# Kernel tuning notes

Measured on AMD Instinct MI355X. Metric: run time of the kernel, lower is better.

The kernel has to match this reference:

```python
import jax, jax.numpy as jnp
from jax import lax
import numpy as np


D_MODEL = 1024
BATCH = 4
SEQ = 8192
DEPTH = 2
DEC_BATCH = 1
DEC_SEQ = 16384

GRID_W = 64
HEAD_DIM = 64
NA_HEADS = 8
NA_KH_MAX = 8
NA_KW = 16
MLA_HEADS = 8
MLA_Q_RANK = 384
MLA_KV_RANK = 256
MLA_NOPE = 64
MLA_ROPE = 32
MLA_V = 64
MLA_THETA = 10000.0
GQA_Q_HEADS = 16
GQA_KV_HEADS = 4
WINDOW = 128
ROPE_THETA = 500000.0
ROT_DIM = HEAD_DIM // 4
D_FF = 2816
CONV_W = 3
BLOCK_Q = 128
ALPHA = (2 * DEPTH) ** 0.25
BETA = (8 * DEPTH) ** -0.25
NORM_EPS = 1e-5
NA_WIDTH = NA_HEADS * HEAD_DIM
L0_IN = 3 * NA_WIDTH + MLA_Q_RANK + MLA_KV_RANK + MLA_ROPE
L1_IN = (GQA_Q_HEADS + 2 * GQA_KV_HEADS) * HEAD_DIM


def layer_norm(x, g, b):
    xf = x.astype(jnp.float32)
    mu = jnp.mean(xf, axis=-1, keepdims=True)
    xc = xf - mu
    var = jnp.mean(xc * xc, axis=-1, keepdims=True)
    y = xc * lax.rsqrt(var + NORM_EPS)
    return (y * g.astype(jnp.float32) + b.astype(jnp.float32)).astype(x.dtype)


def rms_norm(x, g):
    xf = x.astype(jnp.float32)
    y = xf * lax.rsqrt(jnp.mean(xf * xf, axis=-1, keepdims=True) + NORM_EPS)
    return (y * g.astype(jnp.float32)).astype(x.dtype)


def rope(x, theta, rot_dim):
    S = x.shape[1]
    half = rot_dim // 2
    inv = 1.0 / (theta ** (jnp.arange(0, rot_dim, 2, dtype=jnp.float32) / rot_dim))
    ang = jnp.arange(S, dtype=jnp.float32)[:, None] * inv[None, :]
    cos = jnp.cos(ang)[None, :, None, :]
    sin = jnp.sin(ang)[None, :, None, :]
    xr = x[..., :rot_dim].astype(jnp.float32)
    x1, x2 = xr[..., :half], xr[..., half:]
    rot = jnp.concatenate([x1 * cos - x2 * sin, x2 * cos + x1 * sin], axis=-1)
    return jnp.concatenate([rot.astype(x.dtype), x[..., rot_dim:]], axis=-1)


def neighbourhood_attention(q, k, v, rpb):
    B, S, H, dh = q.shape
    rows = S // GRID_W
    kh = min(NA_KH_MAX, rows)
    n = kh * NA_KW
    col = jnp.arange(GRID_W)
    cs = jnp.clip(col - NA_KW // 2, 0, GRID_W - NA_KW)
    key_cols = cs[:, None] + jnp.arange(NA_KW)[None, :]
    dc = jnp.broadcast_to((key_cols - col[:, None])[:, None, :], (GRID_W, kh, NA_KW))
    scale = dh ** -0.5

    def one_row(args):
        q_r, r = args
        rs = jnp.clip(r - kh // 2, 0, rows - kh)
        key_rows = rs + jnp.arange(kh)
        idx = (key_rows[None, :, None] * GRID_W + key_cols[:, None, :]).reshape(GRID_W, n)
        dr = jnp.broadcast_to((key_rows - r)[None, :, None], (GRID_W, kh, NA_KW))
        bias = rpb[:, dr + NA_KH_MAX - 1, dc + NA_KW - 1].reshape(H, GRID_W, n)
        k_g = k[:, idx]
        v_g = v[:, idx]
        s = jnp.einsum('bqhd,bqnhd->bhqn', q_r, k_g).astype(jnp.float32) * scale
        s = s + bias.astype(jnp.float32)[None]
        p = jax.nn.softmax(s, axis=-1).astype(v.dtype)
        return jnp.einsum('bhqn,bqnhd->bqhd', p, v_g)

    q_rows = q.reshape(B, rows, GRID_W, H, dh).transpose(1, 0, 2, 3, 4)
    out = lax.map(one_row, (q_rows, jnp.arange(rows)))
    return out.transpose(1, 0, 2, 3, 4).reshape(B, S, H * dh)


def mla_attention(q_nope, q_rope, k_nope, k_rope, v):
    B, S, H, _ = q_nope.shape
    nb = S // BLOCK_Q
    scale = (MLA_NOPE + MLA_ROPE) ** -0.5

    def blk(args):
        qn, qr = args
        s = jnp.einsum('bqhd,bkhd->bhqk', qn, k_nope) + jnp.einsum('bqhr,bkr->bhqk', qr, k_rope)
        p = jax.nn.softmax(s.astype(jnp.float32) * scale, axis=-1).astype(v.dtype)
        return jnp.einsum('bhqk,bkhd->bqhd', p, v)

    def to_blocks(t):
        return t.reshape(B, nb, BLOCK_Q, *t.shape[2:]).swapaxes(0, 1)

    out = lax.map(blk, (to_blocks(q_nope), to_blocks(q_rope)))
    return out.swapaxes(0, 1).reshape(B, S, H * MLA_V)


def window_gqa_sink(q, k, v, sinks):
    B, S, Hq, dh = q.shape
    Hkv = k.shape[2]
    G = Hq // Hkv
    nb = S // BLOCK_Q
    pad = ((0, 0), (BLOCK_Q, BLOCK_Q), (0, 0), (0, 0))
    kp = jnp.pad(k, pad).reshape(B, nb + 2, BLOCK_Q, Hkv, dh)
    vp = jnp.pad(v, pad).reshape(B, nb + 2, BLOCK_Q, Hkv, dh)
    kb = jnp.concatenate([kp[:, :-2], kp[:, 1:-1], kp[:, 2:]], axis=2)
    vb = jnp.concatenate([vp[:, :-2], vp[:, 1:-1], vp[:, 2:]], axis=2)
    qb = q.reshape(B, nb, BLOCK_Q, Hkv, G, dh)
    s = jnp.einsum('bnqkgd,bnjkd->bnkgqj', qb, kb).astype(jnp.float32) * (dh ** -0.5)
    blk = jnp.arange(nb)[:, None, None]
    qpos = blk * BLOCK_Q + jnp.arange(BLOCK_Q)[None, :, None]
    kpos = (blk - 1) * BLOCK_Q + jnp.arange(3 * BLOCK_Q)[None, None, :]
    valid = (jnp.abs(qpos - kpos) <= WINDOW) & (kpos >= 0) & (kpos < S)
    s = jnp.where(valid[None, :, None, None], s, -jnp.inf)
    sink = sinks.astype(jnp.float32).reshape(1, 1, Hkv, G, 1, 1)
    m = jnp.maximum(jnp.max(s, axis=-1, keepdims=True), sink)
    p = jnp.exp(s - m)
    p = (p / (jnp.sum(p, axis=-1, keepdims=True) + jnp.exp(sink - m))).astype(v.dtype)
    out = jnp.einsum('bnkgqj,bnjkd->bnqkgd', p, vb)
    return out.reshape(B, S, Hq * dh)


def even_layer(x, w_in, rpb, g_qn, w_q_up, g_kvn, w_kv_up, w_out, ln_g, ln_b):
    B, S, _ = x.shape
    h = x @ w_in
    sizes = [NA_WIDTH, NA_WIDTH, NA_WIDTH, MLA_Q_RANK, MLA_KV_RANK]
    splits = [int(c) for c in np.cumsum(sizes)]
    qa, ka, va, q_lat, kv_lat, k_r = jnp.split(h, splits, axis=-1)
    shp = (B, S, NA_HEADS, HEAD_DIM)
    a_out = neighbourhood_attention(qa.reshape(shp), ka.reshape(shp), va.reshape(shp), rpb)
    qm = (rms_norm(q_lat, g_qn) @ w_q_up).reshape(B, S, MLA_HEADS, MLA_NOPE + MLA_ROPE)
    q_nope = qm[..., :MLA_NOPE]
    q_rope = rope(qm[..., MLA_NOPE:], MLA_THETA, MLA_ROPE)
    kvm = (rms_norm(kv_lat, g_kvn) @ w_kv_up).reshape(B, S, MLA_HEADS, MLA_NOPE + MLA_V)
    k_nope, v_m = kvm[..., :MLA_NOPE], kvm[..., MLA_NOPE:]
    k_rope = rope(k_r[:, :, None, :], MLA_THETA, MLA_ROPE)[:, :, 0]
    b_out = mla_attention(q_nope, q_rope, k_nope, k_rope, v_m)
    mix = jnp.concatenate([a_out, b_out], axis=-1) @ w_out
    return layer_norm(ALPHA * x + mix, ln_g, ln_b)


def odd_layer(x, w_in, sinks, w_out, ln_g, ln_b):
    B, S, _ = x.shape
    h = x @ w_in
    qw = GQA_Q_HEADS * HEAD_DIM
    kw = GQA_KV_HEADS * HEAD_DIM
    q, k, v = jnp.split(h, [qw, qw + kw], axis=-1)
    q = rope(q.reshape(B, S, GQA_Q_HEADS, HEAD_DIM), ROPE_THETA, ROT_DIM)
    k = rope(k.reshape(B, S, GQA_KV_HEADS, HEAD_DIM), ROPE_THETA, ROT_DIM)
    v = v.reshape(B, S, GQA_KV_HEADS, HEAD_DIM)
    mix = window_gqa_sink(q, k, v, sinks) @ w_out
    return layer_norm(ALPHA * x + mix, ln_g, ln_b)


def channel_block(x, w_up, conv_w, conv_b, w_down, ln_g, ln_b):
    S = x.shape[1]
    h = x @ w_up
    hp = jnp.pad(h, ((0, 0), (CONV_W // 2, CONV_W // 2), (0, 0)))
    h = sum(hp[:, j:j + S] * conv_w[j] for j in range(CONV_W)) + conv_b
    gate, val = jnp.split(h, 2, axis=-1)
    y = (jax.nn.gelu(gate, approximate=False) * val) @ w_down
    return layer_norm(ALPHA * x + y, ln_g, ln_b)


def encoder(x, even_params, odd_params, ffn_params):
    for layer in range(DEPTH):
        if layer % 2 == 0:
            x = even_layer(x, *even_params)
        else:
            x = odd_layer(x, *odd_params)
        x = channel_block(x, *ffn_params[layer])
    return x


def setup_inputs(seed: int = 0) -> dict:
    key = jax.random.key(seed)
    ks = iter(jax.random.split(key, 40))

    def nrm(shape, scale):
        return jax.random.normal(next(ks), shape, jnp.float32) * scale

    def gain(n):
        return 1.0 + nrm((n,), 0.01)

    d = D_MODEL
    inp = {}
    inp['x_prompt'] = nrm((BATCH, SEQ, d), 1.0)
    inp['x_sample'] = nrm((DEC_BATCH, DEC_SEQ, d), 1.0)
    inp['l0_w_in'] = nrm((d, L0_IN), d ** -0.5)
    inp['l0_rpb'] = nrm((NA_HEADS, 2 * NA_KH_MAX - 1, 2 * NA_KW - 1), 0.1)
    inp['l0_g_q_norm'] = gain(MLA_Q_RANK)
    inp['l0_w_q_up'] = nrm((MLA_Q_RANK, MLA_HEADS * (MLA_NOPE + MLA_ROPE)), MLA_Q_RANK ** -0.5)
    inp['l0_g_kv_norm'] = gain(MLA_KV_RANK)
    inp['l0_w_kv_up'] = nrm((MLA_KV_RANK, MLA_HEADS * (MLA_NOPE + MLA_V)), MLA_KV_RANK ** -0.5)
    inp['l0_w_out'] = nrm((NA_WIDTH + MLA_HEADS * MLA_V, d), BETA * (NA_WIDTH + MLA_HEADS * MLA_V) ** -0.5)
    inp['l0_ln1_g'] = gain(d)
    inp['l0_ln1_b'] = nrm((d,), 0.01)
    inp['l0_ffn_w_up'] = nrm((d, 2 * D_FF), d ** -0.5)
    inp['l0_ffn_conv_w'] = nrm((CONV_W, 2 * D_FF), CONV_W ** -0.5)
    inp['l0_ffn_conv_b'] = nrm((2 * D_FF,), 0.01)
    inp['l0_ffn_w_down'] = nrm((D_FF, d), BETA * D_FF ** -0.5)
    inp['l0_ln2_g'] = gain(d)
    inp['l0_ln2_b'] = nrm((d,), 0.01)
    inp['l1_w_in'] = nrm((d, L1_IN), d ** -0.5)
    inp['l1_sinks'] = nrm((GQA_Q_HEADS,), 1.0)
    inp['l1_w_out'] = nrm((GQA_Q_HEADS * HEAD_DIM, d), BETA * (GQA_Q_HEADS * HEAD_DIM) ** -0.5)
    inp['l1_ln1_g'] = gain(d)
    inp['l1_ln1_b'] = nrm((d,), 0.01)
    inp['l1_ffn_w_up'] = nrm((d, 2 * D_FF), d ** -0.5)
    inp['l1_ffn_conv_w'] = nrm((CONV_W, 2 * D_FF), CONV_W ** -0.5)
    inp['l1_ffn_conv_b'] = nrm((2 * D_FF,), 0.01)
    inp['l1_ffn_w_down'] = nrm((D_FF, d), BETA * D_FF ** -0.5)
    inp['l1_ln2_g'] = gain(d)
    inp['l1_ln2_b'] = nrm((d,), 0.01)
    return inp


def reference(x_prompt, x_sample,
              l0_w_in, l0_rpb, l0_g_q_norm, l0_w_q_up, l0_g_kv_norm, l0_w_kv_up, l0_w_out,
              l0_ln1_g, l0_ln1_b, l0_ffn_w_up, l0_ffn_conv_w, l0_ffn_conv_b, l0_ffn_w_down,
              l0_ln2_g, l0_ln2_b,
              l1_w_in, l1_sinks, l1_w_out, l1_ln1_g, l1_ln1_b,
              l1_ffn_w_up, l1_ffn_conv_w, l1_ffn_conv_b, l1_ffn_w_down, l1_ln2_g, l1_ln2_b):
    even_params = (l0_w_in, l0_rpb, l0_g_q_norm, l0_w_q_up, l0_g_kv_norm, l0_w_kv_up,
                   l0_w_out, l0_ln1_g, l0_ln1_b)
    odd_params = (l1_w_in, l1_sinks, l1_w_out, l1_ln1_g, l1_ln1_b)
    ffn_params = [
        (l0_ffn_w_up, l0_ffn_conv_w, l0_ffn_conv_b, l0_ffn_w_down, l0_ln2_g, l0_ln2_b),
        (l1_ffn_w_up, l1_ffn_conv_w, l1_ffn_conv_b, l1_ffn_w_down, l1_ln2_g, l1_ln2_b),
    ]
    y_prompt = encoder(x_prompt, even_params, odd_params, ffn_params)
    y_sample = encoder(x_sample, even_params, odd_params, ffn_params)
    return (y_prompt, y_sample)
```

## Files before the change

kernel.hip:

```cpp
#include <hip/hip_runtime.h>
#include <hip/hip_cooperative_groups.h>
#include <cstdio>
namespace cg = cooperative_groups;

#ifndef PROBE_MASK
#define PROBE_MASK 0x0
#endif
#ifndef PROBE_SYNCS
#define PROBE_SYNCS 0
#endif
#ifndef MEGA
#define MEGA 1
#endif

typedef _Float16 hf;
typedef _Float16 h8 __attribute__((ext_vector_type(8)));
typedef _Float16 h4 __attribute__((ext_vector_type(4)));
typedef float f4 __attribute__((ext_vector_type(4)));
typedef float f16v __attribute__((ext_vector_type(16)));
#define MFMA32(a, b, c) __builtin_amdgcn_mfma_f32_32x32x16_f16((a), (b), (c), 0, 0, 0)
#define MFMA16(a, b, c) __builtin_amdgcn_mfma_f32_16x16x32_f16((a), (b), (c), 0, 0, 0)
#define DI __device__ __forceinline__
#define LAS __attribute__((address_space(3)))

constexpr int NT = 512;
constexpr int T = 49152;
constexpr int TP = 32768;
constexpr int DM = 1024;
constexpr int DFF = 2816;
constexpr float LOG2E = 1.4426950408889634f;
constexpr float ALPHA = 1.4142135623730951f;
constexpr float EPS = 1e-5f;
constexpr float NEG_BIG = -1e30f;

constexpr size_t SZ_WIN0 = (size_t)2304 * 1024 * 2, SZ_WQUP = (size_t)768 * 384 * 2, SZ_WKVUP = (size_t)1024 * 256 * 2,
                 SZ_WOUT = (size_t)1024 * 1024 * 2, SZ_WUP = (size_t)5632 * 1024 * 2, SZ_WDN = (size_t)1024 * 2816 * 2,
                 SZ_WIN1 = (size_t)1536 * 1024 * 2;
constexpr size_t OFF_WIN0 = 0, OFF_WQUP = OFF_WIN0 + SZ_WIN0, OFF_WKVUP = OFF_WQUP + SZ_WQUP, OFF_WOUT0 = OFF_WKVUP + SZ_WKVUP,
                 OFF_WUP0 = OFF_WOUT0 + SZ_WOUT, OFF_WDN0 = OFF_WUP0 + SZ_WUP, OFF_WIN1 = OFF_WDN0 + SZ_WDN, OFF_WOUT1 = OFF_WIN1 + SZ_WIN1,
                 OFF_WUP1 = OFF_WOUT1 + SZ_WOUT, OFF_WDN1 = OFF_WUP1 + SZ_WUP, OFF_ROPEM = OFF_WDN1 + SZ_WDN;
constexpr size_t SZ_ROPEM = (size_t)16384 * 16 * 4 * 2, SZ_ROPEG = (size_t)16384 * 8 * 4 * 2;
constexpr size_t OFF_ROPEG = OFF_ROPEM + SZ_ROPEM, OFF_SS = OFF_ROPEG + SZ_ROPEG, SZ_SS = (size_t)T * 8 * 4;
constexpr size_t OFF_R1 = OFF_SS + SZ_SS, SZ_R1 = (size_t)T * 1024 * 2;
constexpr size_t OFF_R2 = OFF_R1 + SZ_R1, SZ_R2 = (size_t)T * 1024 * 2;
constexpr size_t OFF_R3 = OFF_R2 + SZ_R2, SZ_R3 = (size_t)T * 2816 * 2;
constexpr size_t OFF_BAR = OFF_R3 + SZ_R3;
constexpr size_t WS_END = OFF_BAR + 16384;
constexpr size_t OFF_XH = OFF_R1, OFF_QM = OFF_R1;
constexpr size_t OFF_AO = OFF_R2, OFF_QL = OFF_R2, OFF_KVL = OFF_R2 + (size_t)T * 384 * 2;
constexpr size_t OFF_U = OFF_R3;
constexpr size_t OFF_QA = OFF_R3, OFF_KA = OFF_QA + (size_t)T * 512 * 2, OFF_VAT = OFF_KA + (size_t)T * 512 * 2, OFF_KN = OFF_VAT + (size_t)T * 512 * 2,
                 OFF_VMT = OFF_KN + (size_t)T * 512 * 2, OFF_KR = OFF_VMT + (size_t)T * 512 * 2;
constexpr size_t OFF_Q1 = OFF_R3, OFF_K1 = OFF_Q1 + (size_t)T * 1024 * 2, OFF_V1T = OFF_K1 + (size_t)T * 256 * 2;
static_assert(OFF_KR + (size_t)T * 32 * 2 <= WS_END, "L0 attention buffers overflow R3");
static_assert(OFF_V1T + (size_t)T * 256 * 2 <= WS_END, "L1 attention buffers overflow R3");

constexpr int CST = 132;
constexpr int LDS_BYTES = 256 * CST * 4;
constexpr int LDS_CW = LDS_BYTES + 16;
constexpr int LDS_TOTAL = LDS_CW + 4096;

struct Params {
    const float* in[28];
    float* out;
    char* ws;
};

DI void seq_of(int t, int& s0, int& L) { if (t < TP) { s0 = t & ~8191; L = 8192; } else { s0 = TP; L = 16384; } }
DI const float* xrow(const Params& p, int t) { return t < TP ? p.in[0] + (size_t)t * DM : p.in[1] + (size_t)(t - TP) * DM; }
DI h8 cvt8(f4 a, f4 b, float s) { h8 v; v[0] = (hf)(a[0] * s); v[1] = (hf)(a[1] * s); v[2] = (hf)(a[2] * s); v[3] = (hf)(a[3] * s); v[4] = (hf)(b[0] * s); v[5] = (hf)(b[1] * s); v[6] = (hf)(b[2] * s); v[7] = (hf)(b[3] * s); return v; }
DI int tid_opaque() { int t = threadIdx.x; asm volatile("" : "+v"(t)); return t; }
DI float wave_sum(float v) { v += __shfl_xor(v, 32); v += __shfl_xor(v, 16); v += __shfl_xor(v, 8); v += __shfl_xor(v, 4); v += __shfl_xor(v, 2); v += __shfl_xor(v, 1); return v; }

DI void prep_weight(const float* __restrict__ src, const float* __restrict__ g, hf* __restrict__ dst, int K, int Nsrc, int Npad, int mode, char* smem) {
    hf* tl = (hf*)smem;
    const int tid = tid_opaque(), nn = tid & 63, kq = tid >> 6, on = tid >> 3, oc = tid & 7;
    const int ntn = Npad >> 6, ntk = K >> 6;
    for (int tile = blockIdx.x; tile < ntn * ntk; tile += gridDim.x) {
        const int tn = tile % ntn, tk = tile / ntn, n0 = tn * 64, k0 = tk * 64;
        int c0 = n0;
        if (mode == 1) { const int t = n0 >> 7; c0 = (n0 & 64) ? (DFF + t * 64) : (t * 64); }
        const int col = c0 + nn;
        __syncthreads();
#pragma unroll
        for (int r = 0; r < 8; ++r) {
            const int kk = kq + 8 * r;
            float x = 0.f;
            if (col < Nsrc) { x = src[(size_t)(k0 + kk) * Nsrc + col]; if (g) x *= g[k0 + kk]; }
            tl[nn * 72 + kk] = (hf)x;
        }
        __syncthreads();
        *(h8*)(dst + (size_t)(n0 + on) * K + k0 + oc * 8) = *(const h8*)(tl + on * 72 + oc * 8);
    }
}

__device__ void phase_prep(const Params& p, char* smem) {
    const long gtid = (long)blockIdx.x * NT + tid_opaque(), gs = (long)gridDim.x * NT;
    char* ws = p.ws;
    prep_weight(p.in[2], nullptr, (hf*)(ws + OFF_WIN0), 1024, 2208, 2304, 0, smem);
    prep_weight(p.in[5], p.in[4], (hf*)(ws + OFF_WQUP), 384, 768, 768, 0, smem);
    prep_weight(p.in[7], p.in[6], (hf*)(ws + OFF_WKVUP), 256, 1024, 1024, 0, smem);
    prep_weight(p.in[8], nullptr, (hf*)(ws + OFF_WOUT0), 1024, 1024, 1024, 0, smem);
    prep_weight(p.in[11], nullptr, (hf*)(ws + OFF_WUP0), 1024, 5632, 5632, 1, smem);
    prep_weight(p.in[14], nullptr, (hf*)(ws + OFF_WDN0), 2816, 1024, 1024, 0, smem);
    prep_weight(p.in[17], nullptr, (hf*)(ws + OFF_WIN1), 1024, 1536, 1536, 0, smem);
    prep_weight(p.in[19], nullptr, (hf*)(ws + OFF_WOUT1), 1024, 1024, 1024, 0, smem);
    prep_weight(p.in[22], nullptr, (hf*)(ws + OFF_WUP1), 1024, 5632, 5632, 1, smem);
    prep_weight(p.in[25], nullptr, (hf*)(ws + OFF_WDN1), 2816, 1024, 1024, 0, smem);
    hf* xh = (hf*)(ws + OFF_XH);
    for (long idx = gtid; idx < (long)T * 128; idx += gs) {
        const int t = (int)(idx >> 7), c = (int)(idx & 127) * 8;
        const float* xr = xrow(p, t) + c;
        const f4 a = *(const f4*)xr, b = *(const f4*)(xr + 4);
        *(h8*)(xh + (size_t)t * DM + c) = cvt8(a, b, 1.f);
    }
    float* rm = (float*)(ws + OFF_ROPEM); float* rg = (float*)(ws + OFF_ROPEG);
    for (long idx = gtid; idx < 16384L * 24; idx += gs) {
        const int pos = (int)(idx / 24), i = (int)(idx % 24);
        double inv;
        if (i < 16) inv = exp2(-(double)i / 16.0 * 13.287712379549449);
        else inv = exp2(-(double)(i - 16) / 8.0 * 18.931568569324174);
        const float angf = (float)pos * (float)inv;
        const double ang = (double)angf;
        const float c = (float)cos(ang), s = (float)sin(ang);
        if (i < 16) { rm[(size_t)pos * 32 + i] = c; rm[(size_t)pos * 32 + 16 + i] = s; }
        else { rg[(size_t)pos * 16 + (i - 16)] = c; rg[(size_t)pos * 16 + 8 + (i - 16)] = s; }
    }
}

constexpr int HTB = 128 * 64 * 2;
DI int lds_byte(int r, int c) { const int st = (r >> 4) * 2 + (c >> 5), rr = r & 15, cc = c & 31, ob = rr * 64 + cc * 2; return st * 1024 + (ob ^ (((ob >> 9) & 1) << 5)); }
DI void stage_rc(int b, int& R, int& C) { const int st = b / 1024, sb = b % 1024, swz = sb ^ (((sb >> 9) & 1) << 5); R = (st >> 1) * 16 + swz / 64; C = (st & 1) * 32 + (swz % 64) / 2; }

DI void tile_coords(int L, int nM, int nN, int& pm, int& pn) {
    const int nwg = nM * nN;
    int wgid = L; { const int q = nwg / 8, r = nwg % 8, xcd = wgid % 8, off = wgid / 8; wgid = (xcd < r ? xcd * (q + 1) : r * (q + 1) + (xcd - r) * q) + off; }
    const int nig = 8 * nN, gid = wgid / nig, fm = gid * 8, gsz = (nM - fm) < 8 ? (nM - fm) : 8;
    pm = fm + ((wgid % nig) % gsz); pn = (wgid % nig) / gsz;
}

DI void gemm256(const hf* __restrict__ A, int lda, int arow0, const hf* __restrict__ Bt, int K, int bcol, LAS char* lds, f4 (&acc)[2][2][4][2], const float* cw = nullptr, const float* cb = nullptr, int tn0 = 0) {
    const int tid = tid_opaque(), wid = __builtin_amdgcn_readfirstlane(tid >> 6), lane = tid & 63, wr = wid >> 2, wc = wid & 3, fr = lane & 15, fq = lane >> 4;
    const int nt = K >> 6;
    unsigned offA[2], offB[2];
#pragma unroll
    for (int i = 0; i < 2; ++i) {
        int R, C; stage_rc(tid * 16 + i * 8192, R, C);
        offA[i] = (unsigned)(R * lda + C) * 2u;
        offB[i] = (unsigned)(R * K + C) * 2u;
    }
    const char* Ab = (const char*)(A + (long)arow0 * lda);
    const char* Bb = (const char*)(Bt + (long)bcol * K);
    const size_t hA = (size_t)128 * lda * 2, hB = (size_t)128 * K * 2;
    const unsigned ldsw = (unsigned)wid * 1024u;
    const int aoff = lds_byte(wr * 64 + fr, fq * 8), boff = lds_byte(wc * 32 + fr, fq * 8);
#define SA(b, h) (((b) * 2 + (h)) * HTB)
#define SB(b, h) ((4 + (b) * 2 + (h)) * HTB)
#define STAGE_A(b, h, kt) do { _Pragma("unroll") for (int _i = 0; _i < 2; ++_i) \
        __builtin_amdgcn_global_load_lds((const unsigned*)(Ab + (h) * hA + (size_t)(kt) * 128 + offA[_i]), (LAS unsigned*)(lds + SA(b, h) + ldsw + _i * 8192), 16, 0, 0); } while (0)
#define STAGE_B(b, h, kt) do { _Pragma("unroll") for (int _i = 0; _i < 2; ++_i) \
        __builtin_amdgcn_global_load_lds((const unsigned*)(Bb + (h) * hB + (size_t)(kt) * 128 + offB[_i]), (LAS unsigned*)(lds + SB(b, h) + ldsw + _i * 8192), 16, 0, 0); } while (0)
#define LDA(dst, b, h) do { _Pragma("unroll") for (int m = 0; m < 4; ++m) _Pragma("unroll") for (int k = 0; k < 2; ++k) dst[m][k] = *(const LAS h8*)(lds + SA(b, h) + aoff + m * 2048 + k * 1024); } while (0)
#define LDB(dst, b, h) do { _Pragma("unroll") for (int n = 0; n < 2; ++n) _Pragma("unroll") for (int k = 0; k < 2; ++k) dst[n][k] = *(const LAS h8*)(lds + SB(b, h) + boff + n * 2048 + k * 1024); } while (0)
#define MMA(ai, bj, At_, Bt_) do { __builtin_amdgcn_s_setprio(1); _Pragma("unroll") for (int m = 0; m < 4; ++m) _Pragma("unroll") for (int n = 0; n < 2; ++n) _Pragma("unroll") for (int k = 0; k < 2; ++k) \
        acc[ai][bj][m][n] = MFMA16(At_[m][k], Bt_[n][k], acc[ai][bj][m][n]); __builtin_amdgcn_s_setprio(0); } while (0)
#define WAIT_V(n) asm volatile("s_waitcnt vmcnt(" #n ")" ::: "memory")
#define WAIT_L(n) asm volatile("s_waitcnt lgkmcnt(" #n ")" ::: "memory")
#define BAR __builtin_amdgcn_s_barrier()
#define SCHED __builtin_amdgcn_sched_barrier(0)
#pragma unroll
    for (int a_ = 0; a_ < 2; ++a_)
#pragma unroll
        for (int b_ = 0; b_ < 2; ++b_)
#pragma unroll
            for (int m = 0; m < 4; ++m)
#pragma unroll
                for (int n = 0; n < 2; ++n) acc[a_][b_][m][n] = (f4){0.f, 0.f, 0.f, 0.f};
    h8 At[4][2], B0[2][2], B1[2][2];
    WAIT_V(0);
    __syncthreads();
    STAGE_B(0, 0, 0); STAGE_A(0, 0, 0);
    STAGE_B(0, 1, 0); STAGE_A(0, 1, 0);
    if (cw) {
#pragma unroll
        for (int hh = 0; hh < 2; ++hh) {
            const int which = (tid >> 7) & 3, c = tid & 127, tn = tn0 + hh;
            const int col = c < 64 ? tn * 64 + c : DFF + tn * 64 + (c - 64);
            const float v = which < 3 ? cw[which * 5632 + col] : cb[col];
            *(LAS float*)(lds + LDS_CW + (hh * 512 + tid) * 4) = v;
        }
    }
    if (wr == 1) BAR;
    WAIT_V(4); BAR;
    STAGE_B(1, 0, 1); STAGE_A(1, 0, 1); STAGE_B(1, 1, 1);
    WAIT_V(6); BAR;
    for (int t = 0; t < nt - 2; t += 2) {
        LDB(B0, 0, 0); SCHED; LDA(At, 0, 0); STAGE_A(1, 1, t + 1);
        WAIT_L(8); BAR; WAIT_L(0); MMA(0, 0, At, B0); BAR; SCHED;
        LDB(B1, 0, 1); STAGE_B(0, 0, t + 2);
        BAR; WAIT_L(0); MMA(0, 1, At, B1); BAR;
        LDA(At, 0, 1); STAGE_A(0, 0, t + 2);
        BAR; WAIT_L(0); MMA(1, 0, At, B0); BAR; SCHED;
        STAGE_B(0, 1, t + 2);
        WAIT_V(6); BAR; MMA(1, 1, At, B1); BAR;
        LDB(B0, 1, 0); SCHED; LDA(At, 1, 0); STAGE_A(0, 1, t + 2);
        WAIT_L(8); BAR; WAIT_L(0); MMA(0, 0, At, B0); BAR; SCHED;
        LDB(B1, 1, 1); STAGE_B(1, 0, t + 3);
        BAR; WAIT_L(0); MMA(0, 1, At, B1); BAR;
        LDA(At, 1, 1); STAGE_A(1, 0, t + 3);
        BAR; WAIT_L(0); MMA(1, 0, At, B0); BAR; SCHED;
        STAGE_B(1, 1, t + 3);
        WAIT_V(6); BAR; MMA(1, 1, At, B1); BAR;
    }
    { LDB(B0, 0, 0); LDA(At, 0, 0); STAGE_A(1, 1, nt - 1);
      BAR; WAIT_L(0); MMA(0, 0, At, B0); BAR;
      LDB(B1, 0, 1); BAR; WAIT_L(0); MMA(0, 1, At, B1); BAR;
      LDA(At, 0, 1); WAIT_V(4); BAR; WAIT_L(0); MMA(1, 0, At, B0); MMA(1, 1, At, B1); BAR; }
    { LDB(B0, 1, 0); LDA(At, 1, 0); WAIT_V(2); BAR; WAIT_L(0); MMA(0, 0, At, B0); BAR;
      LDB(B1, 1, 1); WAIT_V(0); BAR; WAIT_L(0); MMA(0, 1, At, B1); BAR;
      LDA(At, 1, 1); BAR; WAIT_L(0); MMA(1, 0, At, B0); MMA(1, 1, At, B1); BAR; }
    if (wr == 0) BAR;
#undef SA
#undef SB
#undef STAGE_A
#undef STAGE_B
#undef LDA
#undef LDB
#undef MMA
}

template <int BJ> DI void stage_half(const f4 (&acc)[2][2][4][2], float* C) {
    __syncthreads();
    const int tid = tid_opaque(), wid = tid >> 6, lane = tid & 63, wr = wid >> 2, wc = wid & 3, fr = lane & 15, fq = lane >> 4;
#pragma unroll
    for (int ai = 0; ai < 2; ++ai)
#pragma unroll
        for (int m = 0; m < 4; ++m)
#pragma unroll
            for (int n = 0; n < 2; ++n)
#pragma unroll
                for (int j = 0; j < 4; ++j) C[(ai * 128 + wr * 64 + m * 16 + fq * 4 + j) * CST + wc * 32 + n * 16 + fr] = acc[ai][BJ][m][n][j];
    __syncthreads();
}

// ... 85 lines not shown
            for (int j = 0; j < 4; ++j) {
                a[j] = a[j] * cs[j] + sg * pa[j] * cs[16 + j];
                b[j] = b[j] * cs[4 + j] + sg * pb[j] * cs[20 + j];
            }
        }
        *(h8*)(Qm + (size_t)t * 768 + n) = cvt8(a, b, rq);
    }
}
DI void epi_kvup(const Params& p, float* C, int m0, int tn  ) {
    char* ws = p.ws;
    hf* Kn = (hf*)(ws + OFF_KN); hf* VmT = (hf*)(ws + OFF_VMT);
    const float* SS = (const float*)(ws + OFF_SS);
    const int tid = tid_opaque();
    if (tid < 256) { const float* s = SS + (size_t)(m0 + tid) * 8; C[tid * CST + 128] = rsqrtf((s[3] + s[4]) * (1.f / 256.f) + EPS); }
    __syncthreads();
    const int cc = tid & 7, rb = tid >> 3;
#pragma unroll
    for (int i = 0; i < 4; ++i) {
        const int r = rb + 64 * i, t = m0 + r;
        f4 a, b; ld8(C, r, 8 * cc, a, b);
        *(h8*)(Kn + (size_t)t * 512 + tn * 64 + 8 * cc) = cvt8(a, b, C[r * CST + 128]);
    }
    store_transposed<64, true>(C, 64, VmT + (size_t)tn * 64 * T, m0);
}

DI void epi_res(const Params& p, const float* C, int m0, int tn, bool res_from_input) {
    const int tid = tid_opaque(), cc = tid & 15, rb = tid >> 4;
    hf* Xh = (hf*)(p.ws + OFF_XH);
#pragma unroll
    for (int i = 0; i < 8; ++i) {
        const int r = rb + 32 * i, t = m0 + r, n = tn * 128 + 8 * cc;
        f4 a, b; ld8(C, r, 8 * cc, a, b);
        hf* yp = Xh + (size_t)t * DM + n;
        f4 r0, r1;
        if (res_from_input) { const float* rp = xrow(p, t) + n; r0 = *(const f4*)rp; r1 = *(const f4*)(rp + 4); }
        else { const h8 rv = *(const h8*)yp; r0 = (f4){(float)rv[0], (float)rv[1], (float)rv[2], (float)rv[3]}; r1 = (f4){(float)rv[4], (float)rv[5], (float)rv[6], (float)rv[7]}; }
        *(h8*)yp = cvt8(r0 * ALPHA + a, r1 * ALPHA + b, 1.f);
    }
}

DI float gelu_exact(float v) {
    const float t = __builtin_amdgcn_rcpf(fmaf(fabsf(v), 0.2316418882f, 1.0f));
    float q = fmaf(t, 0.5307027145f, -0.7265760135f); q = fmaf(q, t, 0.7107068705f); q = fmaf(q, t, -0.142248368f); q = fmaf(q, t, 0.127414796f); q *= t;
    const float e = __builtin_amdgcn_exp2f(v * v * -0.72134752044f);
    const float m = v * (q * e);
    return v < 0.f ? m : v - m;
}
DI void epi_ffn(const Params& p, const float* C, int s0, int L, int pos0, int tn, const float* cw, const float* cb) {
    hf* U = (hf*)(p.ws + OFF_U);
    const int tid = tid_opaque(), cc = tid & 7, rb = tid >> 3;
#pragma unroll 1
    for (int hh = 0; hh < 2; ++hh) {
        const int lc = 8 * cc + 4 * hh, gc = tn * 64 + lc;
        const float* st = (const float*)((const char*)C + LDS_CW) + (tn & 1) * 512;
        const f4 wg0 = *(const f4*)(st + lc), wg1 = *(const f4*)(st + 128 + lc), wg2 = *(const f4*)(st + 256 + lc), bg = *(const f4*)(st + 384 + lc);
        const f4 wv0 = *(const f4*)(st + 64 + lc), wv1 = *(const f4*)(st + 128 + 64 + lc), wv2 = *(const f4*)(st + 256 + 64 + lc), bv = *(const f4*)(st + 384 + 64 + lc);
#pragma unroll 1
        for (int i = 0; i < 4; ++i) {
            const int lr = rb + 64 * i, pos = pos0 + lr;
            if (lr >= 1 && lr <= 254 && pos < L) {
                const f4 zero = {0.f, 0.f, 0.f, 0.f};
                const bool hm = pos - 1 >= 0, hp = pos + 1 < L;
                const f4 g0 = hm ? *(const f4*)(C + (lr - 1) * CST + lc) : zero, g1 = *(const f4*)(C + lr * CST + lc), g2 = hp ? *(const f4*)(C + (lr + 1) * CST + lc) : zero;
                const f4 v0 = hm ? *(const f4*)(C + (lr - 1) * CST + 64 + lc) : zero, v1 = *(const f4*)(C + lr * CST + 64 + lc), v2 = hp ? *(const f4*)(C + (lr + 1) * CST + 64 + lc) : zero;
                const f4 gt = wg0 * g0 + wg1 * g1 + wg2 * g2 + bg;
                const f4 vl = wv0 * v0 + wv1 * v1 + wv2 * v2 + bv;
                h4 o;
#pragma unroll
                for (int j = 0; j < 4; ++j) o[j] = (hf)(gelu_exact(gt[j]) * vl[j]);
                *(h4*)(U + (size_t)(s0 + pos) * DFF + gc) = o;
            }
        }
    }
}

DI void epi_in1(const Params& p, const float* C, int m0, int tn) {
    char* ws = p.ws;
    hf* Q1 = (hf*)(ws + OFF_Q1); hf* K1 = (hf*)(ws + OFF_K1); hf* V1t = (hf*)(ws + OFF_V1T);
    const float* rg = (const float*)(ws + OFF_ROPEG);
    const int tid = tid_opaque(), cc = tid & 15, rb = tid >> 4;
    if (tn >= 10) { store_transposed<128, false>(C, 0, V1t + (size_t)(tn - 10) * 128 * T, m0); return; }
    int s0, L; seq_of(m0, s0, L);
    const int cw8 = cc & 7;
    hf* dst = tn < 8 ? Q1 : K1; const int ld = tn < 8 ? 1024 : 256, cbase = (tn < 8 ? tn : tn - 8) * 128;
    const float scale = tn < 8 ? 0.125f * LOG2E : 1.f;
#pragma unroll
    for (int i = 0; i < 8; ++i) {
        const int r = rb + 32 * i, t = m0 + r, pos = t - s0;
        f4 a, b; ld8(C, r, 8 * cc, a, b);
        if (cw8 < 2) {
            f4 pa, pb;
            if (cw8 == 0) ld8(C, r, 8 * cc + 8, pa, pb); else ld8(C, r, 8 * cc - 8, pa, pb);
            const float* cs = rg + (size_t)pos * 16;
            const float sg = cw8 == 0 ? -1.f : 1.f;
#pragma unroll
            for (int j = 0; j < 4; ++j) {
                a[j] = a[j] * cs[j] + sg * pa[j] * cs[8 + j];
                b[j] = b[j] * cs[4 + j] + sg * pb[j] * cs[12 + j];
            }
        }
        *(h8*)(dst + (size_t)t * ld + cbase + 8 * cc) = cvt8(a, b, scale);
    }
}

enum { G_IN0 = 0, G_UP = 1, G_RES_IN = 2, G_RES = 3, G_FFN = 4, G_IN1 = 5 };
template <int KIND, int HALF_> DI void run_epi(const Params& p, float* C, int m0, int pn, bool second, int s0, int L, int pos0, const float* cw, const float* cb) {
    const int tn = pn * 2 + HALF_;
    if (KIND == G_IN0) epi_in0(p, C, m0, tn);
    else if (KIND == G_UP) { if (!second) epi_qup(p, C, m0, tn); else epi_kvup(p, C, m0, tn); }
    else if (KIND == G_RES_IN) epi_res(p, C, m0, tn, true);
    else if (KIND == G_RES) epi_res(p, C, m0, tn, false);
    else if (KIND == G_FFN) epi_ffn(p, C, s0, L, pos0, tn, cw, cb);
    else epi_in1(p, C, m0, tn);
}
template <int KIND>
__device__ void phase_gemm(const Params& p, char* smem, const hf* A, int K, const hf* W, int nN, const float* cw, const float* cb) {
    LAS char* lds = (LAS char*)smem;
    float* C = (float*)smem;
    const int nM = KIND == G_FFN ? 197 : 192;
    const int ntile = KIND == G_UP ? 192 * 7 : nM * nN;
    for (int Lx = blockIdx.x; Lx < ntile; Lx += gridDim.x) {
        int pm, pn; const hf* Ax = A; const hf* Wx = W; int Kx = K; bool second = false;
        if (KIND == G_UP) {
            if (Lx < 192 * 3) tile_coords(Lx, 192, 3, pm, pn);
            else { tile_coords(Lx - 192 * 3, 192, 4, pm, pn); second = true; Ax = (const hf*)(p.ws + OFF_KVL); Wx = (const hf*)(p.ws + OFF_WKVUP); Kx = 256; }
        } else tile_coords(Lx, nM, nN, pm, pn);
        int arow0 = pm * 256, s0 = 0, L = 0, pos0 = 0;
        if (KIND == G_FFN) {
            int ti;
            if (pm < 132) { s0 = (pm / 33) * 8192; L = 8192; ti = pm % 33; } else { s0 = TP; L = 16384; ti = pm - 132; }
            pos0 = 254 * ti - 1; arow0 = s0 + pos0;
        }
        f4 acc[2][2][4][2];
        gemm256(Ax, Kx, arow0, Wx, Kx, pn * 256, lds, acc, KIND == G_FFN ? cw : nullptr, cb, pn * 2);
        const int m0 = pm * 256;
        stage_half<0>(acc, C);
        run_epi<KIND, 0>(p, C, m0, pn, second, s0, L, pos0, cw, cb);
        stage_half<1>(acc, C);
        run_epi<KIND, 1>(p, C, m0, pn, second, s0, L, pos0, cw, cb);
    }
}

enum { AT_MLA = 0, AT_NA = 1, AT_SWA = 2 };
struct AttnArgs {
    const hf* Q; int qs;
    const hf* K; int ks;
    const hf* Kx;
    const hf* Vt;
    hf* O;
    int t0;
    int kt0;
    int nkt;
    int R0, rows, kr0;
    int qpos0, kpos0; float sink;
};

template <int DQK, int MODE>
DI void attn_item(const AttnArgs& a, char* smem) {
    constexpr int KST = DQK + 8, VST = 68, KCH = 64 * DQK / 8;
    constexpr int NKC = (KCH + NT - 1) / NT;
    hf* Ks = (hf*)smem;
    hf* Vs = Ks + 64 * KST;
    const float* biasL = (const float*)(smem + 24576);
    const int tid = tid_opaque(), lane = tid & 63, wave = tid >> 6, ql = lane & 31, h = lane >> 5;
    const int qrow = 32 * wave + ql;
    h8 qf[DQK / 16];
    {
        const hf* qp = a.Q + (size_t)(a.t0 + qrow) * a.qs + 8 * h;
#pragma unroll
        for (int s = 0; s < DQK / 16; ++s) qf[s] = *(const h8*)(qp + 16 * s);
    }
    float m = NEG_BIG, l = 0.f;
    if (MODE == AT_SWA) { m = a.sink; l = (h == 0) ? 1.f : 0.f; }
    f16v o[2];
#pragma unroll
    for (int e = 0; e < 16; ++e) { o[0][e] = 0.f; o[1][e] = 0.f; }
    int qr = 0, qc = 0, rsq = 0, csq = 0;
    if (MODE == AT_NA) {
        qr = a.R0 + (qrow >> 6); qc = qrow & 63;
        rsq = qr - 4; rsq = rsq < 0 ? 0 : (rsq > a.rows - 8 ? a.rows - 8 : rsq);
        csq = qc - 8; csq = csq < 0 ? 0 : (csq > 48 ? 48 : csq);
    }
    const int pq = a.qpos0 + qrow;
    const int pqw = a.qpos0 + 32 * wave;
    h8 rk[NKC], rv;
    auto load_tile = [&](int kt) {
        const int tok0 = a.kt0 + 64 * kt;
// ... 381 lines not shown
        cb = cb == NST - 1 ? 0 : cb + 1;
    }
    asm volatile("s_waitcnt vmcnt(0)" ::: "memory");
    lA += __shfl_xor(lA, 32); lB += __shfl_xor(lB, 32);
    const float ia = 1.f / lA, ib = 1.f / lB;
    hf* opA = a.O + (size_t)(a.t0 + rowA) * 1024; hf* opB = opA + (size_t)32 * 1024;
#pragma unroll
    for (int g = 0; g < 4; ++g) {
        h4 v;
        v[0] = (hf)(oA0[4 * g] * ia); v[1] = (hf)(oA0[4 * g + 1] * ia); v[2] = (hf)(oA0[4 * g + 2] * ia); v[3] = (hf)(oA0[4 * g + 3] * ia); *(h4*)(opA + 8 * g + 4 * h) = v;
        v[0] = (hf)(oA1[4 * g] * ia); v[1] = (hf)(oA1[4 * g + 1] * ia); v[2] = (hf)(oA1[4 * g + 2] * ia); v[3] = (hf)(oA1[4 * g + 3] * ia); *(h4*)(opA + 32 + 8 * g + 4 * h) = v;
        v[0] = (hf)(oB0[4 * g] * ib); v[1] = (hf)(oB0[4 * g + 1] * ib); v[2] = (hf)(oB0[4 * g + 2] * ib); v[3] = (hf)(oB0[4 * g + 3] * ib); *(h4*)(opB + 8 * g + 4 * h) = v;
        v[0] = (hf)(oB1[4 * g] * ib); v[1] = (hf)(oB1[4 * g + 1] * ib); v[2] = (hf)(oB1[4 * g + 2] * ib); v[3] = (hf)(oB1[4 * g + 3] * ib); *(h4*)(opB + 32 + 8 * g + 4 * h) = v;
    }
}

__device__ void phase_attn0(const Params& p, char* smem) {
    char* ws = p.ws;
    const int tid = tid_opaque();
    for (int it = blockIdx.x; it < 768 + 1536; it += gridDim.x) {
        AttnArgs a{};
        a.O = (hf*)(ws + OFF_AO);
        if (it < 768) {
            int head, s0, L, t0;
            if (it < 512) { const int u = (it & 7) + 8 * (it >> 7), qb = (it >> 3) & 15; const int sq = u >> 3; head = u & 7; s0 = sq * 8192; L = 8192; t0 = s0 + qb * 512; }
            else { const int j = it - 512; head = j & 7; s0 = TP; L = 16384; t0 = s0 + (j >> 3) * 512; }
            a.Q = (const hf*)p.out + head * 96; a.qs = 768;
            a.K = (const hf*)(ws + OFF_KN) + head * 64; a.ks = 512;
            a.Kx = (const hf*)(ws + OFF_KR);
            a.Vt = (const hf*)(ws + OFF_VMT) + (size_t)head * 64 * T;
            a.O += 512 + head * 64;
            a.t0 = t0; a.kt0 = s0; a.nkt = L / 64;
            mla_item64(a, smem);
        } else {
            const int i2 = it - 768, head = i2 & 7, qblk = i2 >> 3, t0 = qblk * 256;
            int s0, L; seq_of(t0, s0, L);
            const int rows = L / 64, R0 = (t0 - s0) / 64;
            int rs0 = R0 - 4; rs0 = rs0 < 0 ? 0 : (rs0 > rows - 8 ? rows - 8 : rs0);
            int rs1 = R0 + 3 - 4; rs1 = rs1 < 0 ? 0 : (rs1 > rows - 8 ? rows - 8 : rs1);
            __syncthreads();
            float* biasL = (float*)(smem + 24576);
            for (int i = tid; i < 465; i += NT) biasL[i] = p.in[3][head * 465 + i] * LOG2E;
            a.Q = (const hf*)(ws + OFF_QA) + head * 64; a.qs = 512;
            a.K = (const hf*)(ws + OFF_KA) + head * 64; a.ks = 512;
            a.Vt = (const hf*)(ws + OFF_VAT) + (size_t)head * 64 * T;
            a.O += head * 64;
            a.t0 = t0; a.kt0 = s0 + 64 * rs0; a.nkt = rs1 + 8 - rs0;
            a.R0 = R0; a.rows = rows; a.kr0 = rs0;
            attn_item<64, AT_NA>(a, smem);
        }
    }
}

__device__ void phase_attn1(const Params& p, char* smem) {
    char* ws = p.ws;
    for (int it = blockIdx.x; it < 192 * 16; it += gridDim.x) {
        const int hq = it & 15, qblk = it >> 4, t0 = qblk * 256, hkv = hq >> 2;
        int s0, L; seq_of(t0, s0, L);
        const int qpos0 = t0 - s0;
        const int ks = qpos0 - 128 < 0 ? 0 : qpos0 - 128, ke = qpos0 + 384 > L ? L : qpos0 + 384;
        AttnArgs a{};
        a.Q = (const hf*)(ws + OFF_Q1) + hq * 64; a.qs = 1024;
        a.K = (const hf*)(ws + OFF_K1) + hkv * 64; a.ks = 256;
        a.Vt = (const hf*)(ws + OFF_V1T) + (size_t)hkv * 64 * T;
        a.O = (hf*)(ws + OFF_AO) + hq * 64;
        a.t0 = t0; a.kt0 = s0 + ks; a.nkt = (ke - ks) / 64;
        a.qpos0 = qpos0; a.kpos0 = ks; a.sink = p.in[18][hq] * LOG2E;
        attn_item<64, AT_SWA>(a, smem);
    }
}

__device__ void phase_ln(const Params& p, const float* g, const float* b, bool last) {
    const int lane = tid_opaque() & 63;
    const int gw = (blockIdx.x * NT + tid_opaque()) >> 6, nw = gridDim.x * (NT / 64);
    hf* Xh = (hf*)(p.ws + OFF_XH);
    f4 gg[4], bb[4];
#pragma unroll
    for (int i = 0; i < 2; ++i) { gg[2 * i] = *(const f4*)(g + i * 512 + lane * 8); gg[2 * i + 1] = *(const f4*)(g + i * 512 + lane * 8 + 4); bb[2 * i] = *(const f4*)(b + i * 512 + lane * 8); bb[2 * i + 1] = *(const f4*)(b + i * 512 + lane * 8 + 4); }
    for (int row = gw; row < T; row += nw) {
        hf* y = Xh + (size_t)row * DM;
        f4 v[4];
#pragma unroll
        for (int i = 0; i < 2; ++i) {
            const h8 hv = *(const h8*)(y + i * 512 + lane * 8);
            v[2 * i] = (f4){(float)hv[0], (float)hv[1], (float)hv[2], (float)hv[3]}; v[2 * i + 1] = (f4){(float)hv[4], (float)hv[5], (float)hv[6], (float)hv[7]};
        }
        float s = 0.f;
#pragma unroll
        for (int i = 0; i < 4; ++i) s += v[i][0] + v[i][1] + v[i][2] + v[i][3];
        const float mu = wave_sum(s) * (1.f / 1024.f);
        float q = 0.f;
#pragma unroll
        for (int i = 0; i < 4; ++i) { v[i] = v[i] - mu; q += v[i][0] * v[i][0] + v[i][1] * v[i][1] + v[i][2] * v[i][2] + v[i][3] * v[i][3]; }
        const float rstd = rsqrtf(wave_sum(q) * (1.f / 1024.f) + EPS);
#pragma unroll
        for (int i = 0; i < 2; ++i) {
            const f4 o0 = v[2 * i] * rstd * gg[2 * i] + bb[2 * i], o1 = v[2 * i + 1] * rstd * gg[2 * i + 1] + bb[2 * i + 1];
            if (last) { float* op = p.out + (size_t)row * DM + i * 512 + lane * 8; *(f4*)op = o0; *(f4*)(op + 4) = o1; }
            else *(h8*)(y + i * 512 + lane * 8) = cvt8(o0, o1, 1.f);
        }
    }
}


#define XB_TMO      128
#define XB_XCNT(j)  (256  + 64 * (j))
#define XB_XSUB(j)  (1280 + 64 * (j))
#define XB_XGEN(j)  (2304 + 64 * (j))
#define XB_TOP      3328
#define XB_TOPGEN   3392
#define XCD_BAR_WORDS 3456
#define XB_SPIN_CAP (1u << 18)
DI unsigned xb_ld(unsigned* p)              { return __hip_atomic_load(p, __ATOMIC_RELAXED, __HIP_MEMORY_SCOPE_AGENT); }
DI unsigned xb_add(unsigned* p, unsigned v) { return __hip_atomic_fetch_add(p, v, __ATOMIC_RELAXED, __HIP_MEMORY_SCOPE_AGENT); }
DI unsigned xb_xcc_id() { return (unsigned)__builtin_amdgcn_s_getreg((3 << 11) | 20) & 0xFu; }
#define XB_SPIN(cond, bar) do { unsigned _sp = 0; while (cond) { __builtin_amdgcn_s_sleep(1); \
    if ((++_sp & 255u) == 0u) { if (xb_ld(&(bar)[XB_TMO])) break; if (_sp > XB_SPIN_CAP) { atomicAdd(&(bar)[XB_TMO], 1u); break; } } } } while (0)
struct XcdBarrier { unsigned* bar; unsigned x; volatile LAS unsigned* st; };
DI XcdBarrier xcd_barrier_post(unsigned* bar, volatile LAS unsigned* st) {
    XcdBarrier b; b.bar = bar; b.x = xb_xcc_id(); b.st = st;
    if (threadIdx.x == 0) (void)xb_add(&bar[XB_XCNT(b.x)], 1u);
// ... 108 lines not shown
```

Baseline: 5.128 ms.

## Process two GQA query heads per work item sharing K/V tiles in sliding-window attention

Adds a specialized sliding-window attention routine that handles two query heads sharing the same KV head in one work item. Each K/V tile is loaded into LDS once and reused for both heads, which halves the K/V traffic and the item count. It uses 32x32 MFMAs with a register-prefetched K/V pipeline and skips the mask for tiles fully inside the window. Separately, the FFN conv weights are now read straight from global memory in the epilogue instead of being staged into LDS inside the GEMM, which trims LDS use and prologue work. The cost is higher register pressure from the doubled accumulators.

Measured after the change: 5.081 ms. No clear change (-0.9%).

```diff
diff --git a/kernel.hip b/kernel.hip
--- a/kernel.hip
+++ b/kernel.hip
@@ -57,8 +57,7 @@
 
 constexpr int CST = 132;
 constexpr int LDS_BYTES = 256 * CST * 4;
-constexpr int LDS_CW = LDS_BYTES + 16;
-constexpr int LDS_TOTAL = LDS_CW + 4096;
+constexpr int LDS_TOTAL = LDS_BYTES + 16;
 
 struct Params {
     const float* in[28];
@@ -139,7 +138,7 @@
     pm = fm + ((wgid % nig) % gsz); pn = (wgid % nig) / gsz;
 }
 
-DI void gemm256(const hf* __restrict__ A, int lda, int arow0, const hf* __restrict__ Bt, int K, int bcol, LAS char* lds, f4 (&acc)[2][2][4][2], const float* cw = nullptr, const float* cb = nullptr, int tn0 = 0) {
+DI void gemm256(const hf* __restrict__ A, int lda, int arow0, const hf* __restrict__ Bt, int K, int bcol, LAS char* lds, f4 (&acc)[2][2][4][2]) {
     const int tid = tid_opaque(), wid = __builtin_amdgcn_readfirstlane(tid >> 6), lane = tid & 63, wr = wid >> 2, wc = wid & 3, fr = lane & 15, fq = lane >> 4;
     const int nt = K >> 6;
     unsigned offA[2], offB[2];
@@ -181,15 +180,6 @@
     __syncthreads();
     STAGE_B(0, 0, 0); STAGE_A(0, 0, 0);
     STAGE_B(0, 1, 0); STAGE_A(0, 1, 0);
-    if (cw) {
-#pragma unroll
-        for (int hh = 0; hh < 2; ++hh) {
-            const int which = (tid >> 7) & 3, c = tid & 127, tn = tn0 + hh;
-            const int col = c < 64 ? tn * 64 + c : DFF + tn * 64 + (c - 64);
-            const float v = which < 3 ? cw[which * 5632 + col] : cb[col];
-            *(LAS float*)(lds + LDS_CW + (hh * 512 + tid) * 4) = v;
-        }
-    }
     if (wr == 1) BAR;
     WAIT_V(4); BAR;
     STAGE_B(1, 0, 1); STAGE_A(1, 0, 1); STAGE_B(1, 1, 1);
@@ -381,9 +371,8 @@
 #pragma unroll 1
     for (int hh = 0; hh < 2; ++hh) {
         const int lc = 8 * cc + 4 * hh, gc = tn * 64 + lc;
-        const float* st = (const float*)((const char*)C + LDS_CW) + (tn & 1) * 512;
-        const f4 wg0 = *(const f4*)(st + lc), wg1 = *(const f4*)(st + 128 + lc), wg2 = *(const f4*)(st + 256 + lc), bg = *(const f4*)(st + 384 + lc);
-        const f4 wv0 = *(const f4*)(st + 64 + lc), wv1 = *(const f4*)(st + 128 + 64 + lc), wv2 = *(const f4*)(st + 256 + 64 + lc), bv = *(const f4*)(st + 384 + 64 + lc);
+        const f4 wg0 = *(const f4*)(cw + gc), wg1 = *(const f4*)(cw + 5632 + gc), wg2 = *(const f4*)(cw + 2 * 5632 + gc), bg = *(const f4*)(cb + gc);
+        const f4 wv0 = *(const f4*)(cw + DFF + gc), wv1 = *(const f4*)(cw + 5632 + DFF + gc), wv2 = *(const f4*)(cw + 2 * 5632 + DFF + gc), bv = *(const f4*)(cb + DFF + gc);
 #pragma unroll 1
         for (int i = 0; i < 4; ++i) {
             const int lr = rb + 64 * i, pos = pos0 + lr;
@@ -461,7 +450,7 @@
             pos0 = 254 * ti - 1; arow0 = s0 + pos0;
         }
         f4 acc[2][2][4][2];
-        gemm256(Ax, Kx, arow0, Wx, Kx, pn * 256, lds, acc, KIND == G_FFN ? cw : nullptr, cb, pn * 2);
+        gemm256(Ax, Kx, arow0, Wx, Kx, pn * 256, lds, acc);
         const int m0 = pm * 256;
         stage_half<0>(acc, C);
         run_epi<KIND, 0>(p, C, m0, pn, second, s0, L, pos0, cw, cb);
@@ -949,10 +938,108 @@
     }
 }
 
+DI void swa_item2(const AttnArgs& a, const hf* QB, hf* OB, float sinkB, char* smem) {
+    constexpr int KST = 72, VST = 68;
+    hf* Ks = (hf*)smem;
+    hf* Vs = Ks + 64 * KST;
+    const int tid = tid_opaque(), lane = tid & 63, wave = tid >> 6, ql = lane & 31, h = lane >> 5;
+    const int qrow = 32 * wave + ql;
+    h8 qa[4], qb[4];
+    {
+        const hf* pa = a.Q + (size_t)(a.t0 + qrow) * a.qs + 8 * h; const hf* pb = QB + (size_t)(a.t0 + qrow) * a.qs + 8 * h;
+#pragma unroll
+        for (int s = 0; s < 4; ++s) { qa[s] = *(const h8*)(pa + 16 * s); qb[s] = *(const h8*)(pb + 16 * s); }
+    }
+    float mA = a.sink, mB = sinkB, lA = (h == 0) ? 1.f : 0.f, lB = lA;
+    f16v oA0, oA1, oB0, oB1;
+#pragma unroll
+    for (int e = 0; e < 16; ++e) { oA0[e] = 0.f; oA1[e] = 0.f; oB0[e] = 0.f; oB1[e] = 0.f; }
+    const int pq = a.qpos0 + qrow, pqw = a.qpos0 + 32 * wave;
+    const int krow = tid >> 3, kkc = tid & 7;
+    const hf* kbase = a.K + (size_t)(a.kt0 + krow) * a.ks + kkc * 8;
+    const hf* vbase = a.Vt + (size_t)krow * T + a.kt0 + kkc * 8;
+    h8 rk = *(const h8*)kbase, rv = *(const h8*)vbase;
+    for (int kt = 0; kt < a.nkt; ++kt) {
+        __syncthreads();
+        *(h8*)(Ks + krow * KST + kkc * 8) = rk;
+        {
+            h4 lo, hi; lo[0] = rv[0]; lo[1] = rv[1]; lo[2] = rv[2]; lo[3] = rv[3]; hi[0] = rv[4]; hi[1] = rv[5]; hi[2] = rv[6]; hi[3] = rv[7];
+            *(h4*)(Vs + krow * VST + kkc * 8) = lo; *(h4*)(Vs + krow * VST + kkc * 8 + 4) = hi;
+        }
+        __syncthreads();
+        if (kt + 1 < a.nkt) { rk = *(const h8*)(kbase + (size_t)(64 * (kt + 1)) * a.ks); rv = *(const h8*)(vbase + 64 * (kt + 1)); }
+        const int pk0 = a.kpos0 + 64 * kt;
+        if ((pk0 <= pqw + 31 + 128) && (pk0 + 63 >= pqw - 128)) {
+            f16v xA0, xA1, xB0, xB1;
+#pragma unroll
+            for (int e = 0; e < 16; ++e) { xA0[e] = 0.f; xA1[e] = 0.f; xB0[e] = 0.f; xB1[e] = 0.f; }
+            const hf* kp = Ks + ql * KST + 8 * h;
+#pragma unroll
+            for (int s = 0; s < 4; ++s) {
+                const h8 k0 = *(const h8*)(kp + 16 * s), k1 = *(const h8*)(kp + 32 * KST + 16 * s);
+                xA0 = MFMA32(k0, qa[s], xA0); xB0 = MFMA32(k0, qb[s], xB0);
+                xA1 = MFMA32(k1, qa[s], xA1); xB1 = MFMA32(k1, qb[s], xB1);
+            }
+            if (!((pk0 >= pqw + 31 - 128) && (pk0 + 63 <= pqw + 128))) {
+                const int base = pk0 + 4 * h - pq + 128;
+#pragma unroll
+                for (int e = 0; e < 16; ++e) {
+                    const unsigned t0 = (unsigned)(base + (e & 3) + 8 * (e >> 2)), t1 = t0 + 32u;
+                    if (t0 > 256u) { xA0[e] = NEG_BIG; xB0[e] = NEG_BIG; }
+                    if (t1 > 256u) { xA1[e] = NEG_BIG; xB1[e] = NEG_BIG; }
+                }
+            }
+            float mxa = xA0[0], mxb = xB0[0];
+#pragma unroll
+            for (int e = 1; e < 16; ++e) { mxa = fmaxf(mxa, xA0[e]); mxb = fmaxf(mxb, xB0[e]); }
+#pragma unroll
+            for (int e = 0; e < 16; ++e) { mxa = fmaxf(mxa, xA1[e]); mxb = fmaxf(mxb, xB1[e]); }
+            const float pa_ = __shfl_xor(mxa, 32), pb_ = __shfl_xor(mxb, 32);
+            const float mna = fmaxf(mA, fmaxf(mxa, pa_)), mnb = fmaxf(mB, fmaxf(mxb, pb_));
+            const float alA = __builtin_amdgcn_exp2f(mA - mna), alB = __builtin_amdgcn_exp2f(mB - mnb); mA = mna; mB = mnb;
+            float psa = 0.f, psb = 0.f;
+#pragma unroll
+            for (int e = 0; e < 16; ++e) {
+                const float p0 = __builtin_amdgcn_exp2f(xA0[e] - mna), q0 = __builtin_amdgcn_exp2f(xB0[e] - mnb), p1 = __builtin_amdgcn_exp2f(xA1[e] - mna), q1 = __builtin_amdgcn_exp2f(xB1[e] - mnb);
+                xA0[e] = p0; xB0[e] = q0; xA1[e] = p1; xB1[e] = q1; psa += p0 + p1; psb += q0 + q1;
+            }
+            lA = lA * alA + psa; lB = lB * alB + psb;
+#pragma unroll
+            for (int e = 0; e < 16; ++e) { oA0[e] *= alA; oB0[e] *= alB; oA1[e] *= alA; oB1[e] *= alB; }
+#pragma unroll
+            for (int i = 0; i < 2; ++i)
+#pragma unroll
+                for (int sp = 0; sp < 2; ++sp) {
+                    h8 pA, pB;
+#pragma unroll
+                    for (int j = 0; j < 8; ++j) { pA[j] = (hf)(i == 0 ? xA0[8 * sp + j] : xA1[8 * sp + j]); pB[j] = (hf)(i == 0 ? xB0[8 * sp + j] : xB1[8 * sp + j]); }
+#pragma unroll
+                    for (int dt = 0; dt < 2; ++dt) {
+                        const hf* vp = Vs + (32 * dt + ql) * VST + 32 * i + 16 * sp + 4 * h;
+                        const h4 v0 = *(const h4*)vp, v1 = *(const h4*)(vp + 8);
+                        h8 vf; vf[0] = v0[0]; vf[1] = v0[1]; vf[2] = v0[2]; vf[3] = v0[3]; vf[4] = v1[0]; vf[5] = v1[1]; vf[6] = v1[2]; vf[7] = v1[3];
+                        if (dt == 0) { oA0 = MFMA32(vf, pA, oA0); oB0 = MFMA32(vf, pB, oB0); } else { oA1 = MFMA32(vf, pA, oA1); oB1 = MFMA32(vf, pB, oB1); }
+                    }
+                }
+        }
+    }
+    lA += __shfl_xor(lA, 32); lB += __shfl_xor(lB, 32);
+    const float ia = 1.f / lA, ib = 1.f / lB;
+    hf* opA = a.O + (size_t)(a.t0 + qrow) * 1024; hf* opB = OB + (size_t)(a.t0 + qrow) * 1024;
+#pragma unroll
+    for (int g = 0; g < 4; ++g) {
+        h4 v;
+        v[0] = (hf)(oA0[4 * g] * ia); v[1] = (hf)(oA0[4 * g + 1] * ia); v[2] = (hf)(oA0[4 * g + 2] * ia); v[3] = (hf)(oA0[4 * g + 3] * ia); *(h4*)(opA + 8 * g + 4 * h) = v;
+        v[0] = (hf)(oA1[4 * g] * ia); v[1] = (hf)(oA1[4 * g + 1] * ia); v[2] = (hf)(oA1[4 * g + 2] * ia); v[3] = (hf)(oA1[4 * g + 3] * ia); *(h4*)(opA + 32 + 8 * g + 4 * h) = v;
+        v[0] = (hf)(oB0[4 * g] * ib); v[1] = (hf)(oB0[4 * g + 1] * ib); v[2] = (hf)(oB0[4 * g + 2] * ib); v[3] = (hf)(oB0[4 * g + 3] * ib); *(h4*)(opB + 8 * g + 4 * h) = v;
+        v[0] = (hf)(oB1[4 * g] * ib); v[1] = (hf)(oB1[4 * g + 1] * ib); v[2] = (hf)(oB1[4 * g + 2] * ib); v[3] = (hf)(oB1[4 * g + 3] * ib); *(h4*)(opB + 32 + 8 * g + 4 * h) = v;
+    }
+}
+
 __device__ void phase_attn1(const Params& p, char* smem) {
     char* ws = p.ws;
-    for (int it = blockIdx.x; it < 192 * 16; it += gridDim.x) {
-        const int hq = it & 15, qblk = it >> 4, t0 = qblk * 256, hkv = hq >> 2;
+    for (int it = blockIdx.x; it < 192 * 8; it += gridDim.x) {
+        const int pr = it & 7, hq = 2 * pr, qblk = it >> 3, t0 = qblk * 256, hkv = hq >> 2;
         int s0, L; seq_of(t0, s0, L);
         const int qpos0 = t0 - s0;
         const int ks = qpos0 - 128 < 0 ? 0 : qpos0 - 128, ke = qpos0 + 384 > L ? L : qpos0 + 384;
@@ -963,7 +1050,7 @@
         a.O = (hf*)(ws + OFF_AO) + hq * 64;
         a.t0 = t0; a.kt0 = s0 + ks; a.nkt = (ke - ks) / 64;
         a.qpos0 = qpos0; a.kpos0 = ks; a.sink = p.in[18][hq] * LOG2E;
-        attn_item<64, AT_SWA>(a, smem);
+        swa_item2(a, a.Q + 64, a.O + 64, p.in[18][hq + 1] * LOG2E, smem);
     }
 }
 
```
